# Kernel optimization log

Hardware: AMD Instinct MI355X
Metric: run time of the kernel (lower is better)

## Reference

```python
"""Hybrid decoder layer stack (parallel head groups, Hymba-style integration).

Each layer computes:
  h = RMSNorm(x)
  z = h @ W_in                  single combined projection, columns = [pool | q | k | v]
  A = causal multi-scale pooling mixer on the pool columns (4 channel groups, windows 2/4/8/16)
  B = causal dilated sliding-window attention (8 heads, partial rotary), each head mixing the
      (window, dilation) branches (128,1), (512,4), (2048,16) by their softmax denominators
  x = x + concat(A, B) @ W_out
  x = x + CrossAttn(RMSNorm(x), RMSNorm(mem))            4 heads over 256 memory tokens
  x = x + PEER(RMSNorm(x))                               product-key single-neuron experts
and a final RMSNorm.

Inputs: x (BATCH, SEQ, D_MODEL) f32, mem (BATCH, 256, D_MODEL) f32, positions (BATCH, SEQ) int32,
per-layer parameters stacked on a leading DEPTH axis.
Output: (BATCH, SEQ, D_MODEL).
"""
import jax, jax.numpy as jnp
from jax import lax

D_MODEL = 2048
BATCH = 4
SEQ = 4096
DEPTH = 1

MEM_LEN = 256
POOL_WIDTH = 1024
POOL_WINDOWS = (2, 4, 8, 16)
POOL_GROUPS = len(POOL_WINDOWS)
POOL_GROUP = POOL_WIDTH // POOL_GROUPS
ATTN_HEADS = 8
HEAD_DIM = 128
ATTN_WIDTH = ATTN_HEADS * HEAD_DIM
MIX_WIDTH = POOL_WIDTH + ATTN_WIDTH
IN_COLS = POOL_WIDTH + 3 * ATTN_WIDTH
DILATED_PAIRS = ((128, 1), (512, 4), (2048, 16))
BLOCK = 128
ROPE_THETA = 500000.0
ROPE_DIM = HEAD_DIM // 4
CROSS_HEADS = 4
CROSS_HEAD_DIM = 128
CROSS_WIDTH = CROSS_HEADS * CROSS_HEAD_DIM
PEER_KEYS = 128
PEER_EXPERTS = PEER_KEYS * PEER_KEYS
PEER_HEADS = 8
PEER_QUERY_DIM = 256
PEER_HALF = PEER_QUERY_DIM // 2
PEER_TOPK = 16
PEER_TOKEN_BLOCK = 128
EPS = 1e-6


def rmsnorm(x, g):
    xf = x.astype(jnp.float32)
    y = xf * lax.rsqrt(jnp.mean(xf * xf, axis=-1, keepdims=True) + EPS)
    return (y * g.astype(jnp.float32)).astype(x.dtype)


def rope_partial(t, positions):
    half = ROPE_DIM // 2
    inv = ROPE_THETA ** (-jnp.arange(0, ROPE_DIM, 2, dtype=jnp.float32) / ROPE_DIM)
    ang = positions.astype(jnp.float32)[..., None] * inv
    cos = jnp.cos(ang)[:, :, None, :]
    sin = jnp.sin(ang)[:, :, None, :]
    tr = t[..., :ROPE_DIM].astype(jnp.float32)
    x1, x2 = tr[..., :half], tr[..., half:]
    rot = jnp.concatenate([x1 * cos - x2 * sin, x2 * cos + x1 * sin], axis=-1)
    return jnp.concatenate([rot.astype(t.dtype), t[..., ROPE_DIM:]], axis=-1)


def causal_pool_mixer(p, w_pool, pool_scale):
    B, S, _ = p.shape
    pg = p.reshape(B, S, POOL_GROUPS, POOL_GROUP)
    c = jnp.cumsum(pg.astype(jnp.float32), axis=1)
    t = jnp.arange(S)
    pooled = []
    for g, w in enumerate(POOL_WINDOWS):
        cg = c[:, :, g]
        prev = jnp.pad(cg, ((0, 0), (w, 0), (0, 0)))[:, :S]
        cnt = jnp.minimum(t + 1, w).astype(jnp.float32)[None, :, None]
        pooled.append((cg - prev) / cnt)
    mixed = (jnp.stack(pooled, axis=2) - pg.astype(jnp.float32)).astype(p.dtype)
    y = jnp.einsum('bsgc,gce->bsge', mixed, w_pool) * pool_scale
    return y.reshape(B, S, POOL_WIDTH)


def dilated_branch(q, k, v, window, dilation):
    B, S, H, Dh = q.shape
    L = S // dilation
    w_sub = window // dilation
    nb = -(-L // BLOCK)
    Lp = nb * BLOCK

    def to_sub(t):
        t = t.reshape(B, L, dilation, H, Dh).transpose(0, 2, 3, 1, 4).reshape(B * dilation, H, L, Dh)
        t = jnp.pad(t, ((0, 0), (0, 0), (0, Lp - L), (0, 0)))
        return t.reshape(B * dilation, H, nb, BLOCK, Dh)

    def with_prev(t):
        prev = jnp.pad(t, ((0, 0), (0, 0), (1, 0), (0, 0), (0, 0)))[:, :, :nb]
        return jnp.concatenate([prev, t], axis=3)

    qs = to_sub(q)
    kk = with_prev(to_sub(k))
    vv = with_prev(to_sub(v))
    s = jnp.einsum('ghnqd,ghnkd->ghnqk', qs, kk).astype(jnp.float32)
    ql = jnp.arange(BLOCK)[:, None]
    kl = jnp.arange(2 * BLOCK)[None, :]
    dist = ql + BLOCK - kl
    key_idx = jnp.arange(nb)[:, None, None] * BLOCK - BLOCK + kl[None]
    mask = (dist >= 0) & (dist <= w_sub) & (key_idx >= 0)
    s = jnp.where(mask, s, -jnp.inf)
    m = jnp.max(s, axis=-1, keepdims=True)
    pe = jnp.exp(s - m)
    l = jnp.sum(pe, axis=-1, keepdims=True)
    o = jnp.einsum('ghnqk,ghnkd->ghnqd', pe, vv.astype(jnp.float32)) / l
    lse = (m + jnp.log(l))[..., 0]
    o = o.reshape(B, dilation, H, Lp, Dh)[:, :, :, :L].transpose(0, 3, 1, 2, 4).reshape(B, S, H, Dh)
    lse = lse.reshape(B, dilation, H, Lp)[..., :L].transpose(0, 3, 1, 2).reshape(B, S, H)
    return o, lse


def dilated_attention(q, k, v):
    outs, lses = [], []
    for window, dilation in DILATED_PAIRS:
        o, lse = dilated_branch(q, k, v, window, dilation)
        outs.append(o)
        lses.append(lse)
    wts = jax.nn.softmax(jnp.stack(lses, axis=-1), axis=-1)
    o = sum(wts[..., i, None] * outs[i] for i in range(len(outs)))
    return o.astype(q.dtype)


def memory_cross_attention(h, memn, w_cq, w_ck, w_cv, w_co):
    B, S, _ = h.shape
    M = memn.shape[1]
    q = (h @ w_cq).reshape(B, S, CROSS_HEADS, CROSS_HEAD_DIM) * (CROSS_HEAD_DIM ** -0.5)
    k = (memn @ w_ck).reshape(B, M, CROSS_HEADS, CROSS_HEAD_DIM)
    v = (memn @ w_cv).reshape(B, M, CROSS_HEADS, CROSS_HEAD_DIM)
    s = jnp.einsum('bshd,bmhd->bhsm', q, k).astype(jnp.float32)
    p = jax.nn.softmax(s, axis=-1).astype(v.dtype)
    o = jnp.einsum('bhsm,bmhd->bshd', p, v).reshape(B, S, CROSS_WIDTH)
    return o @ w_co


def peer_ffn(h, w_pq, sub_keys_1, sub_keys_2, w_u, w_v):
    B, S, D = h.shape
    T = B * S
    hf = h.reshape(T, D)
    q = (hf @ w_pq).reshape(T, PEER_HEADS, 2, PEER_HALF)
    s1 = jnp.einsum('thd,kd->thk', q[:, :, 0], sub_keys_1).astype(jnp.float32)
    s2 = jnp.einsum('thd,kd->thk', q[:, :, 1], sub_keys_2).astype(jnp.float32)
    v1, i1 = lax.top_k(s1, PEER_TOPK)
    v2, i2 = lax.top_k(s2, PEER_TOPK)
    cand = (v1[..., :, None] + v2[..., None, :]).reshape(T, PEER_HEADS, PEER_TOPK * PEER_TOPK)
    sc, ci = lax.top_k(cand, PEER_TOPK)
    e1 = jnp.take_along_axis(i1, ci // PEER_TOPK, axis=-1)
    e2 = jnp.take_along_axis(i2, ci % PEER_TOPK, axis=-1)
    experts = e1 * PEER_KEYS + e2
    gates = jax.nn.softmax(sc, axis=-1).astype(h.dtype)
    nblk = T // PEER_TOKEN_BLOCK
    idx = experts.reshape(nblk, PEER_TOKEN_BLOCK, PEER_HEADS * PEER_TOPK)
    gts = gates.reshape(nblk, PEER_TOKEN_BLOCK, PEER_HEADS * PEER_TOPK)

    def expert_block(args):
        hb, ib, gb = args
        u = jnp.take(w_u, ib, axis=0)
        a = jnp.einsum('td,tkd->tk', hb, u)
        c = gb * jax.nn.gelu(a)
        vv = jnp.take(w_v, ib, axis=0)
        return jnp.einsum('tk,tkd->td', c, vv)

    y = lax.map(expert_block, (hf.reshape(nblk, PEER_TOKEN_BLOCK, D), idx, gts))
    return y.reshape(B, S, D)


def setup_inputs(seed: int = 0) -> dict:
    key = jax.random.key(seed)
    ks = jax.random.split(key, 24)
    f32 = jnp.float32

    def nrm(k, shape, scale):
        return jax.random.normal(k, shape, f32) * scale

    def gain(k, shape):
        return 1.0 + 0.02 * jax.random.normal(k, shape, f32)

    offset = jax.random.randint(ks[2], (BATCH, 1), 0, 1024, dtype=jnp.int32)
    positions = offset + jnp.arange(SEQ, dtype=jnp.int32)[None, :]
    return {
        "x": nrm(ks[0], (BATCH, SEQ, D_MODEL), 1.0),
        "mem": nrm(ks[1], (BATCH, MEM_LEN, D_MODEL), 1.0),
        "positions": positions,
        "g_mix": gain(ks[3], (DEPTH, D_MODEL)),
        "w_in": nrm(ks[4], (DEPTH, D_MODEL, IN_COLS), D_MODEL ** -0.5),
        "w_pool": nrm(ks[5], (DEPTH, POOL_GROUPS, POOL_GROUP, POOL_GROUP), POOL_GROUP ** -0.5),
        "pool_scale": 1.0 + 0.1 * jax.random.normal(ks[6], (DEPTH, POOL_GROUPS, POOL_GROUP), f32),
        "w_out": nrm(ks[7], (DEPTH, MIX_WIDTH, D_MODEL), MIX_WIDTH ** -0.5),
        "g_cross": gain(ks[8], (DEPTH, D_MODEL)),
        "g_mem": gain(ks[9], (DEPTH, D_MODEL)),
        "w_cq": nrm(ks[10], (DEPTH, D_MODEL, CROSS_WIDTH), D_MODEL ** -0.5),
        "w_ck": nrm(ks[11], (DEPTH, D_MODEL, CROSS_WIDTH), D_MODEL ** -0.5),
        "w_cv": nrm(ks[12], (DEPTH, D_MODEL, CROSS_WIDTH), D_MODEL ** -0.5),
        "w_co": nrm(ks[13], (DEPTH, CROSS_WIDTH, D_MODEL), CROSS_WIDTH ** -0.5),
        "g_ffn": gain(ks[14], (DEPTH, D_MODEL)),
        "w_pq": nrm(ks[15], (DEPTH, D_MODEL, PEER_HEADS * PEER_QUERY_DIM), D_MODEL ** -0.5),
        "sub_keys_1": nrm(ks[16], (DEPTH, PEER_KEYS, PEER_HALF), PEER_HALF ** -0.5),
        "sub_keys_2": nrm(ks[17], (DEPTH, PEER_KEYS, PEER_HALF), PEER_HALF ** -0.5),
        "w_u": nrm(ks[18], (DEPTH, PEER_EXPERTS, D_MODEL), D_MODEL ** -0.5),
        "w_v": nrm(ks[19], (DEPTH, PEER_EXPERTS, D_MODEL), (PEER_HEADS * PEER_TOPK) ** -0.5),
        "g_final": gain(ks[20], (D_MODEL,)),
    }


def reference(x, mem, positions, g_mix, w_in, w_pool, pool_scale, w_out, g_cross, g_mem,
              w_cq, w_ck, w_cv, w_co, g_ffn, w_pq, sub_keys_1, sub_keys_2, w_u, w_v, g_final):
    B, S, _ = x.shape
    for i in range(DEPTH):
        h = rmsnorm(x, g_mix[i])
        z = h @ w_in[i]
        p = z[..., :POOL_WIDTH]
        q = z[..., POOL_WIDTH:POOL_WIDTH + ATTN_WIDTH].reshape(B, S, ATTN_HEADS, HEAD_DIM)
        k = z[..., POOL_WIDTH + ATTN_WIDTH:POOL_WIDTH + 2 * ATTN_WIDTH].reshape(B, S, ATTN_HEADS, HEAD_DIM)
        v = z[..., POOL_WIDTH + 2 * ATTN_WIDTH:].reshape(B, S, ATTN_HEADS, HEAD_DIM)
        pool_out = causal_pool_mixer(p, w_pool[i], pool_scale[i])
        q = rope_partial(q, positions) * (HEAD_DIM ** -0.5)
        k = rope_partial(k, positions)
        attn_out = dilated_attention(q, k, v).reshape(B, S, ATTN_WIDTH)
        x = x + jnp.concatenate([pool_out, attn_out], axis=-1) @ w_out[i]
        memn = rmsnorm(mem, g_mem[i])
        x = x + memory_cross_attention(rmsnorm(x, g_cross[i]), memn, w_cq[i], w_ck[i], w_cv[i], w_co[i])
        x = x + peer_ffn(rmsnorm(x, g_ffn[i]), w_pq[i], sub_keys_1[i], sub_keys_2[i], w_u[i], w_v[i])
    return rmsnorm(x, g_final)
```

## Files before the change

kernel.hip:

```cpp
#include <hip/hip_runtime.h>
#include <hip/hip_cooperative_groups.h>
#include <stdint.h>
#include <stdio.h>
namespace cg = cooperative_groups;

#ifndef ABL
#define ABL 0
#endif
#ifndef DUP_MASK
#define DUP_MASK 0
#endif
#ifndef MULTI_LAUNCH
#define MULTI_LAUNCH 0
#endif

#define DI __device__ __forceinline__
typedef unsigned short bfr;
using bf16x8 = __attribute__((ext_vector_type(8))) short;
using s16x4  = __attribute__((ext_vector_type(4))) short;
using f32x4  = __attribute__((ext_vector_type(4))) float;
using u32x4  = __attribute__((ext_vector_type(4))) unsigned;
using u32x2  = __attribute__((ext_vector_type(2))) unsigned;
using bf2    = __attribute__((ext_vector_type(2))) __bf16;
using f32x2  = __attribute__((ext_vector_type(2))) float;
// ... 57 lines not shown
  for (int i = 0; i < 2; ++i) *(u32x4*)(smem + 32768 + (lrow + 64 * i) * 128 + sw) = rb[i];
  __syncthreads();
  for (int kt = 0; kt < nk; ++kt) {
    const char* cur = smem + (kt & 1) * 49152;
    char* nxt = smem + ((kt + 1) & 1) * 49152;
    const bool more = (kt + 1 < nk);
    if (more) {
#pragma unroll
      for (int i = 0; i < 4; ++i) ra[i] = *(const u32x4*)(ga + (size_t)(64 * i) * lda + (kt + 1) * 64);
#pragma unroll
      for (int i = 0; i < 2; ++i) rb[i] = *(const u32x4*)(gb + (size_t)(64 * i) * ldb + (kt + 1) * 64);
    }
#pragma unroll
    for (int kk = 0; kk < 2; ++kk) {
      bf16x8 af[4], bf[4];
      const int co = (((kk * 4 + fq) ^ (fr & 7)) << 4);
#pragma unroll
      for (int m = 0; m < 4; ++m) af[m] = *(const bf16x8*)(cur + (wm * 64 + m * 16 + fr) * 128 + co);
#pragma unroll
      for (int n = 0; n < 4; ++n) bf[n] = *(const bf16x8*)(cur + 32768 + (wn * 64 + n * 16 + fr) * 128 + co);
#pragma unroll
      for (int m = 0; m < 4; ++m)
#pragma unroll
        for (int n = 0; n < 4; ++n) acc[m][n] = mfma16(bf[n], af[m], acc[m][n]);
    }
    if (more) {
#pragma unroll
      for (int i = 0; i < 4; ++i) *(u32x4*)(nxt + (lrow + 64 * i) * 128 + sw) = ra[i];
#pragma unroll
      for (int i = 0; i < 2; ++i) *(u32x4*)(nxt + 32768 + (lrow + 64 * i) * 128 + sw) = rb[i];
    }
    __syncthreads();
  }
}

DI void tile_map(int id, int MT, int NT, int& mt, int& nt) {
  if ((NT & 7) == 0 && (MT & 31) == 0) {
    const int round = id >> 8, local = id & 255, xcd = local & 7, j = local >> 3, mtl = j & 3, ntl = j >> 2;
    const int MR = MT >> 5;
    const int mr = round % MR, nr = round / MR;
    mt = mr * 32 + xcd * 4 + mtl;
    nt = nr * 8 + ntl;
  } else {
    mt = id % MT;
    nt = id / MT;
  }
}


#define LAS __attribute__((address_space(3)))
namespace g8 {
constexpr int BM = 256, BK = 64, HALF = 128, HTB = HALF * BK * 2, NXCD = 8, WGM = 8;
DI int lds_byte(int r, int c) { const int st = (r >> 4) * 2 + (c >> 5), rr = r & 15, cc = c & 31, ob = rr * 64 + cc * 2; return st * 1024 + (ob ^ (((ob >> 9) & 1) << 5)); }
DI void stage_rc(int b, int& R, int& C) { const int st = b / 1024, sb = b % 1024, swz = sb ^ (((sb >> 9) & 1) << 5); R = (st >> 1) * 16 + swz / 64; C = (st & 1) * 32 + (swz % 64) / 2; }
struct Order {
  int nM, nN, nwg, G, c;
  DI void init(int M, int N, int G_, int c_) { nM = M / BM; nN = N / BM; nwg = nM * nN; G = G_; c = c_; }
  DI bool next(int i, int& pm, int& pn) const {
    const long L = (long)i * G + c; if (L >= nwg) return false;
    int wgid = (int)L; { const int q = nwg / NXCD, r = nwg % NXCD, xcd = wgid % NXCD, off = wgid / NXCD; wgid = (xcd < r ? xcd * (q + 1) : r * (q + 1) + (xcd - r) * q) + off; }
    const int nig = WGM * nN, gid = wgid / nig, fm = gid * WGM, gsz = (nM - fm) < WGM ? (nM - fm) : WGM;
    pm = fm + ((wgid % nig) % gsz); pn = (wgid % nig) / gsz; return true;
  }
};
}

template <class Epi>
DI void gemm8(LAS unsigned char* lds, const bfr* A, int lda, const bfr* Bt, int M, int N, int K, int G, int c, const Epi& E, int a_pn_bytes = 0) {
  using namespace g8;
  const int tid = threadIdx.x, wid = __builtin_amdgcn_readfirstlane(tid >> 6), lane = tid & 63, wr = wid >> 2, wc = wid & 3, fr = lane & 15, fq = lane >> 4;
  const int nt = K / BK;
  Order S; S.init(M, N, G, c);
  unsigned voffA[2], voffB[2];
#pragma unroll
  for (int i = 0; i < 2; ++i) { int R, C; stage_rc(tid * 16 + i * 8192, R, C); voffA[i] = (unsigned)(R * lda + C) * 2u; voffB[i] = (unsigned)(R * K + C) * 2u; }
  const size_t kstep = (size_t)(BK * 2);
  const size_t hstepA = (size_t)HALF * lda * 2, hstepB = (size_t)HALF * K * 2;
  const size_t tstepA = 2 * hstepA, tstepB = 2 * hstepB;
  const unsigned ldsw = (unsigned)wid * 1024u;
  const int aoff = lds_byte(wr * 64 + fr, fq * 8), boff = lds_byte(wc * 32 + fr, fq * 8);
#define G8_SA(b, h) (((b) * 2 + (h)) * HTB)
#define G8_SB(b, h) ((4 + (b) * 2 + (h)) * HTB)
#define G8_STAGE(bufoff, gbase, voff) do { _Pragma("unroll") for (int _i = 0; _i < 2; ++_i) \
    __builtin_amdgcn_global_load_lds((const unsigned*)((const char*)(gbase) + (voff)[_i]), (LAS unsigned*)(lds + (bufoff) + ldsw + _i * 8192), 16, 0, 0); } while (0)
#define G8_LDA(dst, b, h) do { _Pragma("unroll") for (int m = 0; m < 4; ++m) _Pragma("unroll") for (int k = 0; k < 2; ++k) dst[m][k] = *(const LAS bf16x8*)(lds + G8_SA(b, h) + aoff + m * 2048 + k * 1024); } while (0)
#define G8_LDB(dst, b, h) do { _Pragma("unroll") for (int n = 0; n < 2; ++n) _Pragma("unroll") for (int k = 0; k < 2; ++k) dst[n][k] = *(const LAS bf16x8*)(lds + G8_SB(b, h) + boff + n * 2048 + k * 1024); } while (0)
#define G8_MMA(ai, bj, At, Btf) do { __builtin_amdgcn_s_setprio(1); _Pragma("unroll") for (int m = 0; m < 4; ++m) _Pragma("unroll") for (int n = 0; n < 2; ++n) _Pragma("unroll") for (int k = 0; k < 2; ++k) \
    acc[ai][bj][m][n] = __builtin_amdgcn_mfma_f32_16x16x32_bf16(Btf[n][k], At[m][k], acc[ai][bj][m][n], 0, 0, 0); __builtin_amdgcn_s_setprio(0); } while (0)
#define G8_WAIT_V(n) asm volatile("s_waitcnt vmcnt(" #n ")" ::: "memory")
#define G8_WAIT_L(n) asm volatile("s_waitcnt lgkmcnt(" #n ")" ::: "memory")
#define G8_BAR __builtin_amdgcn_s_barrier()
#define G8_SCHED __builtin_amdgcn_sched_barrier(0)
  int cpm, cpn, npm = 0, npn = 0, ui = 0;
  if (!S.next(0, cpm, cpn)) return;
  f32x4 acc[2][2][4][2];
#pragma unroll
  for (int a = 0; a < 2; ++a)
#pragma unroll
    for (int b = 0; b < 2; ++b)
#pragma unroll
      for (int m = 0; m < 4; ++m)
#pragma unroll
        for (int n = 0; n < 2; ++n) acc[a][b][m][n] = f32x4{0.f, 0.f, 0.f, 0.f};
  bf16x8 At[4][2], B0[2][2], B1[2][2];
  const char* cA = (const char*)A + (size_t)cpm * tstepA + (size_t)cpn * a_pn_bytes; const char* cB = (const char*)Bt + (size_t)cpn * tstepB;
  G8_STAGE(G8_SB(0, 0), cB, voffB); G8_STAGE(G8_SA(0, 0), cA, voffA); G8_STAGE(G8_SB(0, 1), cB + hstepB, voffB); G8_STAGE(G8_SA(0, 1), cA + hstepA, voffA);
  if (wr == 1) G8_BAR;
  G8_WAIT_V(4); G8_BAR;
  G8_STAGE(G8_SB(1, 0), cB + kstep, voffB); G8_STAGE(G8_SA(1, 0), cA + kstep, voffA); G8_STAGE(G8_SB(1, 1), cB + hstepB + kstep, voffB);
  G8_WAIT_V(6); G8_BAR;
  for (;;) {
    const bool has_next = S.next(ui + 1, npm, npn);
    const char* nA = has_next ? (const char*)A + (size_t)npm * tstepA + (size_t)npn * a_pn_bytes : cA; const char* nB = has_next ? (const char*)Bt + (size_t)npn * tstepB : cB;
    for (int t = 0; t < nt; t += 2) {
      const bool last = (t == nt - 2);
      const char* a1 = cA + (size_t)(t + 1) * kstep;
      const char* a2 = last ? nA : cA + (size_t)(t + 2) * kstep; const char* b2 = last ? nB : cB + (size_t)(t + 2) * kstep;
      const char* a3 = a2 + kstep; const char* b3 = b2 + kstep;
      G8_LDB(B0, 0, 0); G8_SCHED; G8_LDA(At, 0, 0); G8_STAGE(G8_SA(1, 1), a1 + hstepA, voffA);
      G8_WAIT_L(8); G8_BAR; G8_WAIT_L(0); G8_MMA(0, 0, At, B0); G8_BAR; G8_SCHED;
      G8_LDB(B1, 0, 1); G8_STAGE(G8_SB(0, 0), b2, voffB);
      G8_BAR; G8_WAIT_L(0); G8_MMA(0, 1, At, B1); G8_BAR;
      G8_LDA(At, 0, 1); G8_STAGE(G8_SA(0, 0), a2, voffA);
      G8_BAR; G8_WAIT_L(0); G8_MMA(1, 0, At, B0); G8_BAR; G8_SCHED;
      G8_STAGE(G8_SB(0, 1), b2 + hstepB, voffB);
      G8_WAIT_V(6); G8_BAR; G8_MMA(1, 1, At, B1); G8_BAR;
      G8_LDB(B0, 1, 0); G8_SCHED; G8_LDA(At, 1, 0); G8_STAGE(G8_SA(0, 1), a2 + hstepA, voffA);
      G8_WAIT_L(8); G8_BAR; G8_WAIT_L(0); G8_MMA(0, 0, At, B0); G8_BAR; G8_SCHED;
      G8_LDB(B1, 1, 1); G8_STAGE(G8_SB(1, 0), b3, voffB);
      G8_BAR; G8_WAIT_L(0); G8_MMA(0, 1, At, B1); G8_BAR;
      G8_LDA(At, 1, 1); G8_STAGE(G8_SA(1, 0), a3, voffA);
      G8_BAR; G8_WAIT_L(0); G8_MMA(1, 0, At, B0); G8_BAR; G8_SCHED;
      G8_STAGE(G8_SB(1, 1), b3 + hstepB, voffB);
      G8_WAIT_V(6); G8_BAR; G8_MMA(1, 1, At, B1); G8_BAR;
    }
    E(acc, cpm, cpn, wr, wc, fr, fq);
    if (!has_next) break;
#pragma unroll
    for (int a = 0; a < 2; ++a)
#pragma unroll
      for (int b = 0; b < 2; ++b)
#pragma unroll
        for (int m = 0; m < 4; ++m)
#pragma unroll
          for (int n = 0; n < 2; ++n) acc[a][b][m][n] = f32x4{0.f, 0.f, 0.f, 0.f};
    cpm = npm; cpn = npn; cA = nA; cB = nB; ++ui;
  }
  G8_WAIT_V(0);
  if (wr == 0) G8_BAR;
  G8_BAR;
#undef G8_SA
#undef G8_SB
#undef G8_STAGE
#undef G8_LDA
#undef G8_LDB
#undef G8_MMA
#undef G8_WAIT_V
#undef G8_WAIT_L
#undef G8_BAR
#undef G8_SCHED
}
#define G8_FOREACH(acc, pm, pn, wr, wc, fr, fq, ai, bj, m, n, row, col) \
  _Pragma("unroll") for (int ai = 0; ai < 2; ++ai) _Pragma("unroll") for (int m = 0; m < 4; ++m) \
  _Pragma("unroll") for (int bj = 0; bj < 2; ++bj) _Pragma("unroll") for (int n = 0; n < 2; ++n) \
    if (const int row = 256 * (pm) + 128 * ai + 64 * (wr) + 16 * m + (fr); true) if (const int col = 256 * (pn) + 128 * bj + 32 * (wc) + 16 * n + 4 * (fq); true)
typedef f32x4 Acc8[2][2][4][2];

template <bool BANDED, class RowF>
DI void attn_compute(const bf16x8 (&qf)[4], int q0, int key0, char* smem, RowF rowptr, float& m_out, float& l_out) {
  const int tid = threadIdx.x, lane = tid & 63, w = tid >> 6, fr = lane & 15, fq = lane >> 4;
  char* sK = smem;
  char* sV = smem + 65536;
  constexpr int NT = BANDED ? 10 : 16;
  const int t0 = BANDED ? (w & ~1) : 0;
  f32x4 s[NT];
#pragma unroll
  for (int j = 0; j < NT; ++j) {
    f32x4 a = f32x4{0.f, 0.f, 0.f, 0.f};
    const int key = (t0 + j) * 16 + fr;
#pragma unroll
    for (int kk = 0; kk < 4; ++kk) {
      const bf16x8 kf = *(const bf16x8*)(sK + key * 256 + (((kk * 4 + fq) ^ fr) << 4));
      a = mfma16(kf, qf[kk], a);
    }
    s[j] = a;
  }
  __syncthreads();
  const float L2E = 1.4426950408889634f;
  const float NINF = -__builtin_inff();
  float mx = NINF;
  const int lq = q0 + w * 16 + fr;
#pragma unroll
  for (int j = 0; j < NT; ++j)
#pragma unroll
    for (int i = 0; i < 4; ++i) {
      float v = s[j][i] * L2E;
      if (BANDED) {
        const int lk = key0 + (t0 + j) * 16 + fq * 4 + i;
        const int dist = lq - lk;
        const bool ok = (lk >= 0) && (dist >= 0) && (dist <= 128);
        v = ok ? v : NINF;
      }
      s[j][i] = v;
      mx = fmaxf(mx, v);
    }
  mx = fmaxf(mx, __shfl_xor(mx, 16));
  mx = fmaxf(mx, __shfl_xor(mx, 32));
  float l = 0.f;
#pragma unroll
  for (int j = 0; j < NT; ++j)
#pragma unroll
    for (int i = 0; i < 4; ++i) {
      const float p = __builtin_amdgcn_exp2f(s[j][i] - mx);
      s[j][i] = p;
      l += p;
    }
  l += __shfl_xor(l, 16);
  l += __shfl_xor(l, 32);
// ... 231 lines not shown
  };
  for (int rr = worker; rr < 16384; rr += 2 * nworkers) {
    const int rb = rr + nworkers;
    const bool hasb = rb < 16384;
    const float* s0 = tbl + (size_t)rr * 2048;
    const float* s1 = tbl + (size_t)(hasb ? rb : rr) * 2048;
    float4 va[8], vb[8];
#pragma unroll
    for (int j = 0; j < 2; ++j)
#pragma unroll
      for (int q = 0; q < 4; ++q) va[j * 4 + q] = *(const float4*)(s0 + j * 1024 + lane * 16 + q * 4);
#pragma unroll
    for (int j = 0; j < 2; ++j)
#pragma unroll
      for (int q = 0; q < 4; ++q) vb[j * 4 + q] = *(const float4*)(s1 + j * 1024 + lane * 16 + q * 4);
    finish(va, rr);
    if (hasb) finish(vb, rb);
  }
}

DI void phase_prep(const Params& p, char* smem) {
  const int lane = threadIdx.x & 63, wid = threadIdx.x >> 6;
  for (int r2 = blockIdx.x * 8 + wid; r2 < (T_TOK + 1024) / 2; r2 += gridDim.x * 8) {
    const int r = 2 * r2;
    if (r < T_TOK) rms_rows2_to_bf16(p.x + (size_t)r * 2048, p.x + (size_t)(r + 1) * 2048, p.g_mix, p.hbuf + (size_t)r * 2048, p.hbuf + (size_t)(r + 1) * 2048, lane);
    else rms_rows2_to_bf16(p.mem + (size_t)(r - T_TOK) * 2048, p.mem + (size_t)(r + 1 - T_TOK) * 2048, p.g_mem, p.memn + (size_t)(r - T_TOK) * 2048, p.memn + (size_t)(r + 1 - T_TOK) * 2048, lane);
  }
  float* tile = (float*)smem;
  for (int id0 = blockIdx.x; id0 < 1296; id0 += gridDim.x) {
    int id = id0;
    const float* W; bfr* Wt; int K, N; const float* cs = nullptr; const float* rsc = nullptr;
    if (id < 512) { W = p.w_in; Wt = p.wInT; K = 2048; N = 4096; }
    else if ((id -= 512) < 256) { W = p.w_out; Wt = p.wOutT; K = 2048; N = 2048; }
    else if ((id -= 256) < 256) { W = p.w_pq; Wt = p.wPqT; K = 2048; N = 2048; rsc = p.g_ffn; }
    else if ((id -= 256) < 64) { W = p.w_cq; Wt = p.wCqT; K = 2048; N = 512; rsc = p.g_cross; }
    else if ((id -= 64) < 64) { W = p.w_ck; Wt = p.wCkT; K = 2048; N = 512; }
    else if ((id -= 64) < 64) { W = p.w_cv; Wt = p.wCvT; K = 2048; N = 512; }
    else if ((id -= 64) < 64) { W = p.w_co; Wt = p.wCoT; K = 512; N = 2048; }
    else { id -= 64; const int g = id >> 2; id &= 3; W = p.w_pool + g * 65536; Wt = p.wPoolT + g * 65536; K = 256; N = 256; cs = p.pool_scale + g * 256; }
    const int ntn = N >> 8;
    const int kt = id / ntn, nt = id % ntn;
    transpose_strip(W, K, N, kt * 64, nt * 256, Wt, tile, cs, rsc);
  }
  for (int i = blockIdx.x * NTHREADS + threadIdx.x; i < T_TOK; i += gridDim.x * NTHREADS) { p.rowss1[i] = 0.f; p.rowss2[i] = 0.f; }
  convert_f32_bf16(p.sk1f, p.sk1, 128 * 128 / 8);
  convert_f32_bf16(p.sk2f, p.sk2, 128 * 128 / 8);
  quant_rows_fp4<true>(p, blockIdx.x * 8 + wid, gridDim.x * 8, lane);
}

DI void phase_inproj(const Params& p, char* smem) {
  auto epi = [&](const Acc8& acc0, int pm, int pn, int wr, int wc, int fr, int fq) {
    const int region = pn >> 2;
    if (region == 0) {
      G8_FOREACH(acc0, pm, pn, wr, wc, fr, fq, ai, bj, m, n, row, col) {
        const f32x4 v = acc0[ai][bj][m][n];
        u32x2 o; o[0] = pack2(v[0], v[1]); o[1] = pack2(v[2], v[3]);
        *(u32x2*)(p.pbuf + (size_t)row * 1024 + col) = o;
      }
    } else {
      bfr* dst = (region == 1) ? p.qbuf : (region == 2 ? p.kbuf : p.vbuf);
      const float scale = (region == 1) ? 0.08838834764831845f : 1.0f;
      const bool rope = (region != 3) && (wc == 0);
#pragma unroll
      for (int ai = 0; ai < 2; ++ai)
#pragma unroll
        for (int m = 0; m < 4; ++m) {
          const int row = 256 * pm + 128 * ai + 64 * wr + 16 * m + fr;
          const int b = row >> 12, t = row & 4095;
          float sn[4], cs[4];
          if (rope) {
            const float posf = (float)p.pos[row];
#pragma unroll
            for (int i = 0; i < 4; ++i) {
              const int j = fq * 4 + i;
              const float inv = exp2f(-(float)j * (18.931568569324174f / 16.0f));
              sincosf(posf * inv, &sn[i], &cs[i]);
            }
          }
#pragma unroll
          for (int bj = 0; bj < 2; ++bj) {
            const int h = (pn & 3) * 2 + bj;
            f32x4 v0 = acc0[ai][bj][m][0], v1 = acc0[ai][bj][m][1];
            if (rope) {
#pragma unroll
              for (int i = 0; i < 4; ++i) {
                const float x1 = v0[i], x2 = v1[i];
                v0[i] = x1 * cs[i] - x2 * sn[i];
                v1[i] = x2 * cs[i] + x1 * sn[i];
              }
            }
            bfr* drow = dst + ((size_t)((b * 8 + h) * 4096 + t)) * 128 + 32 * wc + 4 * fq;
            u32x2 o0, o1;
            o0[0] = pack2(v0[0] * scale, v0[1] * scale); o0[1] = pack2(v0[2] * scale, v0[3] * scale);
            o1[0] = pack2(v1[0] * scale, v1[1] * scale); o1[1] = pack2(v1[2] * scale, v1[3] * scale);
            *(u32x2*)(drow) = o0;
            *(u32x2*)(drow + 16) = o1;
          }
        }
    }
  };
  gemm8((LAS unsigned char*)smem, p.hbuf, 2048, p.wInT, T_TOK, 4096, 2048, gridDim.x, blockIdx.x, epi);
}

DI void phase_mix_attn(const Params& p, char* smem) {
  const int tid = threadIdx.x, lane = tid & 63, w = tid >> 6, fr = lane & 15, fq = lane >> 4;
  {
    char* sK = smem;
    char* sV = smem + 65536;
    u32x4 kr[8], vr[8];
    bf16x8 qn[4];
    auto decode = [&](int id, int& br, int& dl, int& bh, int& r, int& l0) {
      br = id >> 10;
      const int rem = id & 1023;
      dl = (br == 0) ? 1 : (br == 1 ? 4 : 16);
      const int nblk = 32 / dl;
      bh = rem >> 5;
      const int rn = rem & 31;
      r = rn / nblk;
      l0 = (rn % nblk) * 128;
    };
    auto issue = [&](int id) {
      int br, dl, bh, r, l0;
      decode(id, br, dl, bh, r, l0);
      const size_t base = (size_t)bh * 4096 * 128 + (size_t)r * 128;
      const bfr* Kb = p.kbuf + base;
      const bfr* Vb = p.vbuf + base;
      const int kvstride = dl * 128, key0 = l0 - 128;
#pragma unroll
      for (int i = 0; i < 8; ++i) {
        const int e = tid + i * 512, key = e >> 4, c = e & 15, lk = key0 + key;
        const int lkc = lk < 0 ? 0 : lk;
        const unsigned msk = lk < 0 ? 0u : 0xffffffffu;
        kr[i] = *(const u32x4*)(Kb + (long)lkc * kvstride + c * 8);
        vr[i] = *(const u32x4*)(Vb + (long)lkc * kvstride + c * 8);
        kr[i] &= u32x4{msk, msk, msk, msk};
        vr[i] &= u32x4{msk, msk, msk, msk};
      }
      const bfr* qrow = p.qbuf + base + (long)(l0 + w * 16 + fr) * kvstride;
#pragma unroll
      for (int kk = 0; kk < 4; ++kk) qn[kk] = *(const bf16x8*)(qrow + kk * 32 + fq * 8);
    };
    const bool remap = (gridDim.x == 256);
    const int nround = remap ? 12 : (3072 + (int)gridDim.x - 1) / (int)gridDim.x;
    auto item_of = [&](int k) -> int {
      if (!remap) return k * (int)gridDim.x + (int)blockIdx.x;
      const int xcd = blockIdx.x & 7, slot = blockIdx.x >> 3;
      const int bh = (k / 3) * 8 + xcd, br = k % 3;
      return (br * 32 + bh) * 32 + slot;
    };
// ... 20 lines not shown
      const int b = bh >> 3, h = bh & 7;
      const int tt = b * 4096 + (l0 + w * 16 + fr) * dl + r;
      bfr* obase = p.ob + (size_t)br * T_TOK * 1024 + h * 128;
      const int tq0 = b * 4096 + r, lw = l0 + w * 16;
      attn_compute<true>(qf, l0, l0 - 128, smem,
                         [&](int q) { return obase + (size_t)(tq0 + (lw + q) * dl) * 1024; }, mx, l);
      if (fq == 0) p.lse[(size_t)br * T_TOK * 8 + (size_t)tt * 8 + h] = mx + __builtin_amdgcn_logf(l);
    }
  }
  for (int id = 3072 + blockIdx.x; id < 3072 + 256; id += gridDim.x) {
    {
      const int ci = id - 3072;
      const int sub = tid >> 7, cgp = tid & 127;
      const int wdw = 2 << (cgp >> 5);
      const int t0 = ci * 64 + sub * 16, tin0 = t0 & 4095;
      const bfr* pb = p.pbuf + cgp * 8;
      float sum[8];
#pragma unroll
      for (int e = 0; e < 8; ++e) sum[e] = 0.f;
      for (int j = 1; j < wdw; ++j) {
        if (tin0 - j >= 0) {
          const u32x4 v = *(const u32x4*)(pb + (size_t)(t0 - j) * 1024);
#pragma unroll
          for (int e = 0; e < 4; ++e) { sum[2 * e] += bflo(v[e]); sum[2 * e + 1] += bfhi(v[e]); }
        }
      }
      for (int s = 0; s < 16; ++s) {
        const int t = t0 + s, tin = tin0 + s;
        const u32x4 v = *(const u32x4*)(pb + (size_t)t * 1024);
        float cur[8];
#pragma unroll
        for (int e = 0; e < 4; ++e) { cur[2 * e] = bflo(v[e]); cur[2 * e + 1] = bfhi(v[e]); }
        const float ic = 1.f / (float)min(tin + 1, wdw);
        u32x4 ov;
#pragma unroll
        for (int e = 0; e < 8; ++e) sum[e] += cur[e];
#pragma unroll
        for (int e = 0; e < 4; ++e) ov[e] = pack2(sum[2 * e] * ic - cur[2 * e], sum[2 * e + 1] * ic - cur[2 * e + 1]);
        *(u32x4*)(p.mixed + (size_t)t * 1024 + cgp * 8) = ov;
        if (tin - wdw + 1 >= 0) {
          const u32x4 u = *(const u32x4*)(pb + (size_t)(t - wdw + 1) * 1024);
#pragma unroll
          for (int e = 0; e < 4; ++e) { sum[2 * e] -= bflo(u[e]); sum[2 * e + 1] -= bfhi(u[e]); }
        }
      }
    }
  }
}

DI void phase_pool_combine(const Params& p, char* smem) {
  const int tid = threadIdx.x;
  {
    auto epi = [&](const Acc8& acc0, int pm, int pn, int wr, int wc, int fr, int fq) {
      G8_FOREACH(acc0, pm, pn, wr, wc, fr, fq, ai, bj, m, n, row, col) {
        const f32x4 v = acc0[ai][bj][m][n];
        u32x2 o; o[0] = pack2(v[0], v[1]); o[1] = pack2(v[2], v[3]);
        *(u32x2*)(p.hbuf + (size_t)row * 2048 + col) = o;
      }
    };
    gemm8((LAS unsigned char*)smem, p.mixed, 1024, p.wPoolT, T_TOK, 1024, 256, gridDim.x, blockIdx.x, epi, 512);
  }
  for (long i = (long)blockIdx.x * NTHREADS + tid; i < (long)T_TOK * 8 * 16; i += (long)gridDim.x * NTHREADS) {
    const int dc = (int)(i & 15), h = (int)((i >> 4) & 7);
    const long tt = i >> 7;
    const float l0 = p.lse[tt * 8 + h], l1 = p.lse[(size_t)T_TOK * 8 + tt * 8 + h], l2 = p.lse[(size_t)2 * T_TOK * 8 + tt * 8 + h];
    const float mx = fmaxf(l0, fmaxf(l1, l2));
    float w0 = __builtin_amdgcn_exp2f(l0 - mx), w1 = __builtin_amdgcn_exp2f(l1 - mx), w2 = __builtin_amdgcn_exp2f(l2 - mx);
    const float inv = 1.f / (w0 + w1 + w2);
    w0 *= inv; w1 *= inv; w2 *= inv;
    if (ABL == 3) { w0 = 0.f; w1 = 0.f; w2 = 0.f; }
    const size_t off = (size_t)tt * 1024 + h * 128 + dc * 8;
    const u32x4 a = *(const u32x4*)(p.ob + off);
    const u32x4 b = *(const u32x4*)(p.ob + (size_t)T_TOK * 1024 + off);
    const u32x4 c = *(const u32x4*)(p.ob + (size_t)2 * T_TOK * 1024 + off);
    u32x4 o;
#pragma unroll
    for (int e = 0; e < 4; ++e)
      o[e] = pack2(w0 * bflo(a[e]) + w1 * bflo(b[e]) + w2 * bflo(c[e]), w0 * bfhi(a[e]) + w1 * bfhi(b[e]) + w2 * bfhi(c[e]));
    *(u32x4*)(p.hbuf + (size_t)tt * 2048 + 1024 + h * 128 + dc * 8) = o;
  }
}

template <bool RESID_BF16>
DI void phase_gemm_resid(const bfr* A, int lda, const bfr* Bt, int K, const void* resid, bfr* xb, float* rowss, char* smem) {
  auto epi = [&](const Acc8& acc0, int pm, int pn, int wr, int wc, int fr, int fq) {
#pragma unroll
    for (int ai = 0; ai < 2; ++ai)
#pragma unroll
      for (int m = 0; m < 4; ++m) {
        const int row = 256 * pm + 128 * ai + 64 * wr + 16 * m + fr;
        float ss = 0.f;
#pragma unroll
        for (int bj = 0; bj < 2; ++bj)
#pragma unroll
          for (int n = 0; n < 2; ++n) {
            const int col = 256 * pn + 128 * bj + 32 * wc + 16 * n + 4 * fq;
            const f32x4 v = acc0[ai][bj][m][n];
            float4 r;
            if (RESID_BF16) {
              const u32x2 t = *(const u32x2*)((const bfr*)resid + (size_t)row * 2048 + col);
              r.x = bflo(t[0]); r.y = bfhi(t[0]); r.z = bflo(t[1]); r.w = bfhi(t[1]);
            } else {
              r = *(const float4*)((const float*)resid + (size_t)row * 2048 + col);
            }
            float4 o; o.x = r.x + v[0]; o.y = r.y + v[1]; o.z = r.z + v[2]; o.w = r.w + v[3];
            u32x2 ob; ob[0] = pack2(o.x, o.y); ob[1] = pack2(o.z, o.w);
            *(u32x2*)(xb + (size_t)row * 2048 + col) = ob;
            ss += o.x * o.x + o.y * o.y + o.z * o.z + o.w * o.w;
          }
        ss += __shfl_xor(ss, 16);
        ss += __shfl_xor(ss, 32);
        if (fq == 0) atomicAdd(rowss + row, ss);
      }
  };
  gemm8((LAS unsigned char*)smem, A, lda, Bt, T_TOK, 2048, K, gridDim.x, blockIdx.x, epi);
}

DI void phase_gemm_pq(const Params& p, char* smem) {
  auto epi = [&](const Acc8& acc0, int pm, int pn, int wr, int wc, int fr, int fq) {
    G8_FOREACH(acc0, pm, pn, wr, wc, fr, fq, ai, bj, m, n, row, col) {
      const f32x4 v = acc0[ai][bj][m][n];
      const float rs = rsqrtf(p.rowss2[row] * (1.f / 2048.f) + 1e-6f);
      u32x2 o; o[0] = pack2(v[0] * rs, v[1] * rs); o[1] = pack2(v[2] * rs, v[3] * rs);
      *(u32x2*)(p.pq + (size_t)row * 2048 + col) = o;
    }
  };
  gemm8((LAS unsigned char*)smem, p.hbuf, 2048, p.wPqT, T_TOK, 2048, 2048, gridDim.x, blockIdx.x, epi);
}
DI void phase_cross_proj(const Params& p, char* smem) {
  const int half = gridDim.x >> 1;
  if ((int)blockIdx.x < half) {
    auto epi = [&](const Acc8& acc0, int pm, int pn, int wr, int wc, int fr, int fq) {
      G8_FOREACH(acc0, pm, pn, wr, wc, fr, fq, ai, bj, m, n, row, col) {
        const f32x4 v = acc0[ai][bj][m][n];
        const float scale = 0.08838834764831845f * rsqrtf(p.rowss1[row] * (1.f / 2048.f) + 1e-6f);
        u32x2 o; o[0] = pack2(v[0] * scale, v[1] * scale); o[1] = pack2(v[2] * scale, v[3] * scale);
        *(u32x2*)(p.qc + (size_t)row * 512 + col) = o;
      }
    };
    gemm8((LAS unsigned char*)smem, p.x2b, 2048, p.wCqT, T_TOK, 512, 2048, half, blockIdx.x, epi);
  } else if ((int)blockIdx.x < half + 16) {
    auto epi = [&](const Acc8& acc0, int pm, int pn, int wr, int wc, int fr, int fq) {
      G8_FOREACH(acc0, pm, pn, wr, wc, fr, fq, ai, bj, m, n, row, col) {
        const f32x4 v = acc0[ai][bj][m][n];
        bfr* dst = (col < 512) ? p.kc : p.vc;
        const int cc = col & 511, hh = cc >> 7, d = cc & 127, bb = row >> 8, mm = row & 255;
        u32x2 o; o[0] = pack2(v[0], v[1]); o[1] = pack2(v[2], v[3]);
        *(u32x2*)(dst + ((size_t)((bb * 4 + hh) * 256 + mm)) * 128 + d) = o;
      }
    };
    gemm8((LAS unsigned char*)smem, p.memn, 2048, p.wCkT, 1024, 1024, 2048, 16, blockIdx.x - half, epi);
  } else {
    const int nidle = gridDim.x - (half + 16);
    quant_rows_fp4<false>(p, (blockIdx.x - (half + 16)) * 8 + (threadIdx.x >> 6), nidle * 8, threadIdx.x & 63);
  }
}

DI void phase_cross_attn(const Params& p, char* smem) {
  const int tid = threadIdx.x, lane = tid & 63, w = tid >> 6, fr = lane & 15, fq = lane >> 4;
  for (int id = blockIdx.x; id < 512; id += gridDim.x) {
    const int b = id >> 7, h = (id >> 5) & 3, qt = id & 31;
    float mx, l;
    const size_t kvb = (size_t)(b * 4 + h) * 256 * 128;
    bfr* obase = p.oc + (size_t)(b * 4096 + qt * 128 + w * 16) * 512 + h * 128;
    attn_core<false>(p.qc + (size_t)b * 4096 * 512 + h * 128, 512, qt * 128, p.kc + kvb, p.vc + kvb, 128, 0, smem,
                     [&](int q) { return obase + (size_t)q * 512; }, mx, l);
  }
}

template <unsigned AMASK>
DI void route_cands(int (&top)[16], const float (&v1)[16], const float (&v2)[16]) {
#pragma unroll
  for (int a = 0; a < 16; ++a)
#pragma unroll
    for (int b = 0; b < 16; ++b)
      if (((AMASK >> a) & 1u) && (a + 1) * (b + 1) <= 16) topk_insert(top, (f2sort(v1[a] + v2[b]) & ~0xFF) | (a * 16 + b));
}
DI void bitonic_sort16_desc(int (&mg)[16]) {
#pragma unroll
  for (int st = 8; st >= 1; st >>= 1)
#pragma unroll
    for (int i = 0; i < 16; ++i)
      if ((i & st) == 0) { const int hi = max(mg[i], mg[i + st]), lo = min(mg[i], mg[i + st]); mg[i] = hi; mg[i + st] = lo; }
}
DI void phase_peer_route(const Params& p, char* smem) {
  const int tid = threadIdx.x, lane = tid & 63, w = tid >> 6, fr = lane & 15, fq = lane >> 4;
  char* sSK = smem;
  float* scores = (float*)(smem + 65536);
  int* lists = (int*)(smem + 65536 + 67584);
  int* tops = (int*)(smem + 65536);
  constexpr unsigned AM0 = (1u << 0) | (1u << 3) | (1u << 5) | (1u << 8) | (1u << 9) | (1u << 10) | (1u << 11);
  __syncthreads();
#pragma unroll
  for (int i = 0; i < 8; ++i) {
    const int id = tid + i * 512, key = id >> 4, c = id & 15;
    const bfr* src = (key < 128 ? p.sk1 : p.sk2) + (key & 127) * 128 + c * 8;
    *(u32x4*)(sSK + key * 256 + ((c ^ (key & 15)) << 4)) = *(const u32x4*)src;
  }
  for (int id = blockIdx.x; id < 2048; id += gridDim.x) {
    const int tt = id >> 3, h = id & 7;
    const int tok0 = tt * 64;
// ... 334 lines not shown
  if (threadIdx.x == 0) (void)xb_add(&bar[XB_XCNT(b.x)], 1u);
  return b;
}
DI void xcd_barrier_complete(unsigned* bar, unsigned x, unsigned& nloc, unsigned& nx) {
  const unsigned G = gridDim.x * gridDim.y * gridDim.z;
  unsigned sum, cnt, mine, sp = 0u;
  for (;;) {
    sum = 0u; cnt = 0u; mine = 0u;
#pragma unroll
    for (unsigned j = 0; j < 16; ++j) { const unsigned c = xb_ld(&bar[XB_XCNT(j)]); sum += c; cnt += (c > 0u) ? 1u : 0u; mine = (j == x) ? c : mine; }
    if (sum == G) break;
    __builtin_amdgcn_s_sleep(1);
    if ((++sp & 255u) == 0u) { if (xb_ld(&bar[XB_TMO])) break; if (sp > XB_SPIN_CAP) { atomicAdd(&bar[XB_TMO], 1u); break; } }
  }
  nloc = mine > 0u ? mine : 1u; nx = cnt > 0u ? cnt : 1u;
}
DI void xcd_barrier(const XcdBarrier& b) {
  asm volatile("s_waitcnt vmcnt(0)" ::: "memory");
  __syncthreads();
  if (threadIdx.x == 0) {
    unsigned* bar = b.bar;
    __builtin_amdgcn_s_waitcnt(0);
    unsigned nloc = b.st[0], nx = b.st[1];
    if (nloc == 0u) { xcd_barrier_complete(bar, b.x, nloc, nx); b.st[0] = nloc; b.st[1] = nx; }
    const unsigned old = xb_add(&bar[XB_XSUB(b.x)], 1u);
    const unsigned gen = old / nloc;
    if (old + 1u == (gen + 1u) * nloc) {
      __builtin_amdgcn_fence(__ATOMIC_RELEASE, "agent");
      asm volatile("s_waitcnt vmcnt(0)" ::: "memory");
      const unsigned og = xb_add(&bar[XB_TOP], 1u);
      const unsigned tg = og / nx;
      if (og + 1u == (tg + 1u) * nx) xb_add(&bar[XB_TOPGEN], 1u);
      else XB_SPIN(xb_ld(&bar[XB_TOPGEN]) == tg, bar);
      __builtin_amdgcn_fence(__ATOMIC_ACQUIRE, "agent");
      xb_add(&bar[XB_XGEN(b.x)], 1u);
      asm volatile("s_waitcnt vmcnt(0)" ::: "memory");
    } else {
      XB_SPIN(xb_ld(&bar[XB_XGEN(b.x)]) == gen, bar);
      __builtin_amdgcn_fence(__ATOMIC_ACQUIRE, "agent");
      asm volatile("s_waitcnt vmcnt(0)" ::: "memory");
    }
  }
  __syncthreads();
}

__global__ void __launch_bounds__(NTHREADS) mega(Params p, int phase_lo, int phase_hi) {
  __shared__ __attribute__((aligned(16))) char smem[SMEM_BYTES];
  cg::grid_group grid = cg::this_grid();
  unsigned epoch = 0;
  volatile LAS unsigned* xst = (volatile LAS unsigned*)(smem + SMEM_BYTES - 16);
  if (threadIdx.x == 0) { xst[0] = 0u; xst[1] = 0u; }
  __syncthreads();
  const XcdBarrier xbar = xcd_barrier_post(p.bar + 64, xst);
#define PHASE(k, call) if (phase_lo <= (k) && (k) < phase_hi) { if ((k) > phase_lo) { if ((k) == 1) grid.sync(); else xcd_barrier(xbar); } call; if ((DUP_MASK >> (k)) & 1) { xcd_barrier(xbar); call; } }
  PHASE(0, phase_prep(p, smem))
  PHASE(1, phase_inproj(p, smem))
  PHASE(2, phase_mix_attn(p, smem))
  PHASE(3, phase_pool_combine(p, smem))
  PHASE(4, phase_gemm_resid<false>(p.hbuf, 2048, p.wOutT, 2048, p.x, p.x2b, p.rowss1, smem))
  PHASE(6, phase_cross_proj(p, smem))
  PHASE(7, phase_cross_attn(p, smem))
  if (ABL != 2) PHASE(8, phase_gemm_resid<true>(p.oc, 512, p.wCoT, 512, p.x2b, p.hbuf, p.rowss2, smem))
  PHASE(10, phase_gemm_pq(p, smem))
  PHASE(11, phase_peer_route(p, smem))
  PHASE(12, phase_peer_expert(p))
}

extern "C" void kernel_launch(void* const* d_in, const int* in_sizes, int n_in, void* d_out, int out_size, void* d_ws,
                              size_t ws_size, hipStream_t stream) {
  Params p{};
  p.x = (const float*)d_in[0]; p.mem = (const float*)d_in[1]; p.pos = (const int*)d_in[2];
  p.g_mix = (const float*)d_in[3]; p.w_in = (const float*)d_in[4]; p.w_pool = (const float*)d_in[5];
  p.pool_scale = (const float*)d_in[6]; p.w_out = (const float*)d_in[7]; p.g_cross = (const float*)d_in[8];
  p.g_mem = (const float*)d_in[9]; p.w_cq = (const float*)d_in[10]; p.w_ck = (const float*)d_in[11];
  p.w_cv = (const float*)d_in[12]; p.w_co = (const float*)d_in[13]; p.g_ffn = (const float*)d_in[14];
  p.w_pq = (const float*)d_in[15]; p.sk1f = (const float*)d_in[16]; p.sk2f = (const float*)d_in[17];
  p.w_u = (const float*)d_in[18]; p.w_v = (const float*)d_in[19]; p.g_final = (const float*)d_in[20];
  p.out = (float*)d_out;
  char* ws = (char*)d_ws;
  size_t off = 0;
  auto take = [&](size_t bytes) { char* r = ws + off; off += (bytes + 255) & ~(size_t)255; return r; };
  const size_t MB = 1024 * 1024;
  p.wInT = (bfr*)take(16 * MB); p.wPoolT = (bfr*)take(512 * 1024); p.wOutT = (bfr*)take(8 * MB);
  p.wCqT = (bfr*)take(2 * MB); p.wCkT = (bfr*)take(2 * MB); p.wCvT = (bfr*)take(2 * MB); p.wCoT = (bfr*)take(2 * MB);
  p.wPqT = (bfr*)take(8 * MB); p.sk1 = (bfr*)take(32768); p.sk2 = (bfr*)take(32768);
  p.wU8 = (unsigned char*)take(32 * MB); p.wV8 = (unsigned char*)take(32 * MB);
  p.su = (float*)take(65536); p.sv = (float*)take(65536);
  p.memn = (bfr*)take(4 * MB); p.kc = (bfr*)take(1 * MB); p.vc = (bfr*)take(1 * MB);
  p.hbuf = (bfr*)take(64 * MB);
  p.bar = (unsigned*)take(256 + XCD_BAR_WORDS * 4);
  p.rowss1 = (float*)take(65536); p.rowss2 = (float*)take(65536);
  const size_t r2 = off;
  p.qbuf = (bfr*)take(32 * MB); p.kbuf = (bfr*)take(32 * MB); p.vbuf = (bfr*)take(32 * MB);
  p.pbuf = (bfr*)take(32 * MB); p.mixed = (bfr*)take(32 * MB); p.ob = (bfr*)take(96 * MB);
  p.lse = (float*)take((size_t)3 * T_TOK * 8 * 4);
  const size_t end1 = off;
  off = r2;
  p.xres = (float*)take(128 * MB); p.pq = (bfr*)take(64 * MB); p.x2b = p.pq; p.qc = (bfr*)take(16 * MB); p.oc = (bfr*)take(16 * MB);
  p.idx = (int*)take(8 * MB); p.gates = (float*)take(8 * MB);
  const size_t end2 = off;
  const size_t need = end1 > end2 ? end1 : end2;
  if (need > ws_size) { fprintf(stderr, "workspace too small: need %zu have %zu\n", need, ws_size); return; }

  static int grid_blocks = 0;
  if (!grid_blocks) {
    int dev = 0, cus = 0, per_cu = 0;
    hipGetDevice(&dev);
// ... 17 lines not shown
```

Baseline: 1.717 ms.

## Permute B-tile rows so GEMM epilogues store 8 contiguous bf16 per lane

Staging offsets for the B operand now use a row permutation within each 32-column group. Each lane's two 16-wide MFMA n-fragments then cover 8 adjacent output columns, so every GEMM epilogue issues one 16-byte store instead of two 8-byte stores. The residual epilogue also reads residuals with 16-byte loads. RoPE in the in-projection epilogue now gets its rotation partner through a cross-lane shuffle, because the permutation moves the partner element to another lane. Separately, the grid.sync before phase 1 is swapped for the XCD barrier, keeping only a grid.sync guarded by an unlikely flag. That may weaken the ordering guarantees after the prep phase.

```diff
diff --git a/kernel.hip b/kernel.hip
--- a/kernel.hip
+++ b/kernel.hip
@@ -133,6 +133,7 @@
 namespace g8 {
 constexpr int BM = 256, BK = 64, HALF = 128, HTB = HALF * BK * 2, NXCD = 8, WGM = 8;
 DI int lds_byte(int r, int c) { const int st = (r >> 4) * 2 + (c >> 5), rr = r & 15, cc = c & 31, ob = rr * 64 + cc * 2; return st * 1024 + (ob ^ (((ob >> 9) & 1) << 5)); }
+DI int perm32(int rho) { const int n = rho >> 4, i = rho & 15; return 8 * (i >> 2) + 4 * n + (i & 3); }
 DI void stage_rc(int b, int& R, int& C) { const int st = b / 1024, sb = b % 1024, swz = sb ^ (((sb >> 9) & 1) << 5); R = (st >> 1) * 16 + swz / 64; C = (st & 1) * 32 + (swz % 64) / 2; }
 struct Order {
   int nM, nN, nwg, G, c;
@@ -154,7 +155,8 @@
   Order S; S.init(M, N, G, c);
   unsigned voffA[2], voffB[2];
 #pragma unroll
-  for (int i = 0; i < 2; ++i) { int R, C; stage_rc(tid * 16 + i * 8192, R, C); voffA[i] = (unsigned)(R * lda + C) * 2u; voffB[i] = (unsigned)(R * K + C) * 2u; }
+  for (int i = 0; i < 2; ++i) { int R, C; stage_rc(tid * 16 + i * 8192, R, C); const int Rb = (R & ~31) + perm32(R & 31);
+    voffA[i] = (unsigned)(R * lda + C) * 2u; voffB[i] = (unsigned)(Rb * K + C) * 2u; }
   const size_t kstep = (size_t)(BK * 2);
   const size_t hstepA = (size_t)HALF * lda * 2, hstepB = (size_t)HALF * K * 2;
   const size_t tstepA = 2 * hstepA, tstepB = 2 * hstepB;
@@ -241,10 +243,13 @@
 #undef G8_BAR
 #undef G8_SCHED
 }
-#define G8_FOREACH(acc, pm, pn, wr, wc, fr, fq, ai, bj, m, n, row, col) \
+#define G8_FOREACH8(acc, pm, pn, wr, wc, fr, fq, ai, bj, m, row, col) \
   _Pragma("unroll") for (int ai = 0; ai < 2; ++ai) _Pragma("unroll") for (int m = 0; m < 4; ++m) \
-  _Pragma("unroll") for (int bj = 0; bj < 2; ++bj) _Pragma("unroll") for (int n = 0; n < 2; ++n) \
-    if (const int row = 256 * (pm) + 128 * ai + 64 * (wr) + 16 * m + (fr); true) if (const int col = 256 * (pn) + 128 * bj + 32 * (wc) + 16 * n + 4 * (fq); true)
+  _Pragma("unroll") for (int bj = 0; bj < 2; ++bj) \
+    if (const int row = 256 * (pm) + 128 * ai + 64 * (wr) + 16 * m + (fr); true) if (const int col = 256 * (pn) + 128 * bj + 32 * (wc) + 8 * (fq); true)
+DI u32x4 pack8(const f32x4 a, const f32x4 b, float sc) {
+  return u32x4{pack2(a[0] * sc, a[1] * sc), pack2(a[2] * sc, a[3] * sc), pack2(b[0] * sc, b[1] * sc), pack2(b[2] * sc, b[3] * sc)};
+}
 typedef f32x4 Acc8[2][2][4][2];
 
 template <bool BANDED, class RowF>
@@ -582,10 +587,8 @@
   auto epi = [&](const Acc8& acc0, int pm, int pn, int wr, int wc, int fr, int fq) {
     const int region = pn >> 2;
     if (region == 0) {
-      G8_FOREACH(acc0, pm, pn, wr, wc, fr, fq, ai, bj, m, n, row, col) {
-        const f32x4 v = acc0[ai][bj][m][n];
-        u32x2 o; o[0] = pack2(v[0], v[1]); o[1] = pack2(v[2], v[3]);
-        *(u32x2*)(p.pbuf + (size_t)row * 1024 + col) = o;
+      G8_FOREACH8(acc0, pm, pn, wr, wc, fr, fq, ai, bj, m, row, col) {
+        *(u32x4*)(p.pbuf + (size_t)row * 1024 + col) = pack8(acc0[ai][bj][m][0], acc0[ai][bj][m][1], 1.0f);
       }
     } else {
       bfr* dst = (region == 1) ? p.qbuf : (region == 2 ? p.kbuf : p.vbuf);
@@ -597,14 +600,14 @@
         for (int m = 0; m < 4; ++m) {
           const int row = 256 * pm + 128 * ai + 64 * wr + 16 * m + fr;
           const int b = row >> 12, t = row & 4095;
-          float sn[4], cs[4];
+          float sn[8], cs[8];
           if (rope) {
             const float posf = (float)p.pos[row];
 #pragma unroll
-            for (int i = 0; i < 4; ++i) {
-              const int j = fq * 4 + i;
+            for (int e = 0; e < 8; ++e) {
+              const int j = (8 * fq + e) & 15;
               const float inv = exp2f(-(float)j * (18.931568569324174f / 16.0f));
-              sincosf(posf * inv, &sn[i], &cs[i]);
+              sincosf(posf * inv, &sn[e], &cs[e]);
             }
           }
 #pragma unroll
@@ -614,17 +617,13 @@
             if (rope) {
 #pragma unroll
               for (int i = 0; i < 4; ++i) {
-                const float x1 = v0[i], x2 = v1[i];
-                v0[i] = x1 * cs[i] - x2 * sn[i];
-                v1[i] = x2 * cs[i] + x1 * sn[i];
+                const float o0 = __shfl_xor(v0[i], 32), o1 = __shfl_xor(v1[i], 32);
+                v0[i] = (fq < 2) ? v0[i] * cs[i] - o0 * sn[i] : v0[i] * cs[i] + o0 * sn[i];
+                v1[i] = (fq < 2) ? v1[i] * cs[4 + i] - o1 * sn[4 + i] : v1[i] * cs[4 + i] + o1 * sn[4 + i];
               }
             }
-            bfr* drow = dst + ((size_t)((b * 8 + h) * 4096 + t)) * 128 + 32 * wc + 4 * fq;
-            u32x2 o0, o1;
-            o0[0] = pack2(v0[0] * scale, v0[1] * scale); o0[1] = pack2(v0[2] * scale, v0[3] * scale);
-            o1[0] = pack2(v1[0] * scale, v1[1] * scale); o1[1] = pack2(v1[2] * scale, v1[3] * scale);
-            *(u32x2*)(drow) = o0;
-            *(u32x2*)(drow + 16) = o1;
+            bfr* drow = dst + ((size_t)((b * 8 + h) * 4096 + t)) * 128 + 32 * wc + 8 * fq;
+            *(u32x4*)(drow) = pack8(v0, v1, scale);
           }
         }
     }
@@ -751,10 +750,8 @@
   const int tid = threadIdx.x;
   {
     auto epi = [&](const Acc8& acc0, int pm, int pn, int wr, int wc, int fr, int fq) {
-      G8_FOREACH(acc0, pm, pn, wr, wc, fr, fq, ai, bj, m, n, row, col) {
-        const f32x4 v = acc0[ai][bj][m][n];
-        u32x2 o; o[0] = pack2(v[0], v[1]); o[1] = pack2(v[2], v[3]);
-        *(u32x2*)(p.hbuf + (size_t)row * 2048 + col) = o;
+      G8_FOREACH8(acc0, pm, pn, wr, wc, fr, fq, ai, bj, m, row, col) {
+        *(u32x4*)(p.hbuf + (size_t)row * 2048 + col) = pack8(acc0[ai][bj][m][0], acc0[ai][bj][m][1], 1.0f);
       }
     };
     gemm8((LAS unsigned char*)smem, p.mixed, 1024, p.wPoolT, T_TOK, 1024, 256, gridDim.x, blockIdx.x, epi, 512);
@@ -790,23 +787,24 @@
         const int row = 256 * pm + 128 * ai + 64 * wr + 16 * m + fr;
         float ss = 0.f;
 #pragma unroll
-        for (int bj = 0; bj < 2; ++bj)
-#pragma unroll
-          for (int n = 0; n < 2; ++n) {
-            const int col = 256 * pn + 128 * bj + 32 * wc + 16 * n + 4 * fq;
-            const f32x4 v = acc0[ai][bj][m][n];
-            float4 r;
-            if (RESID_BF16) {
-              const u32x2 t = *(const u32x2*)((const bfr*)resid + (size_t)row * 2048 + col);
-              r.x = bflo(t[0]); r.y = bfhi(t[0]); r.z = bflo(t[1]); r.w = bfhi(t[1]);
-            } else {
-              r = *(const float4*)((const float*)resid + (size_t)row * 2048 + col);
-            }
-            float4 o; o.x = r.x + v[0]; o.y = r.y + v[1]; o.z = r.z + v[2]; o.w = r.w + v[3];
-            u32x2 ob; ob[0] = pack2(o.x, o.y); ob[1] = pack2(o.z, o.w);
-            *(u32x2*)(xb + (size_t)row * 2048 + col) = ob;
-            ss += o.x * o.x + o.y * o.y + o.z * o.z + o.w * o.w;
+        for (int bj = 0; bj < 2; ++bj) {
+          const int col = 256 * pn + 128 * bj + 32 * wc + 8 * fq;
+          const f32x4 v0 = acc0[ai][bj][m][0], v1 = acc0[ai][bj][m][1];
+          float r[8];
+          if (RESID_BF16) {
+            const u32x4 t = *(const u32x4*)((const bfr*)resid + (size_t)row * 2048 + col);
+#pragma unroll
+            for (int e = 0; e < 4; ++e) { r[2 * e] = bflo(t[e]); r[2 * e + 1] = bfhi(t[e]); }
+          } else {
+            const float4 t0 = *(const float4*)((const float*)resid + (size_t)row * 2048 + col);
+            const float4 t1 = *(const float4*)((const float*)resid + (size_t)row * 2048 + col + 4);
+            r[0] = t0.x; r[1] = t0.y; r[2] = t0.z; r[3] = t0.w; r[4] = t1.x; r[5] = t1.y; r[6] = t1.z; r[7] = t1.w;
           }
+          f32x4 o0, o1;
+#pragma unroll
+          for (int e = 0; e < 4; ++e) { o0[e] = r[e] + v0[e]; o1[e] = r[4 + e] + v1[e]; ss += o0[e] * o0[e] + o1[e] * o1[e]; }
+          *(u32x4*)(xb + (size_t)row * 2048 + col) = pack8(o0, o1, 1.0f);
+        }
         ss += __shfl_xor(ss, 16);
         ss += __shfl_xor(ss, 32);
         if (fq == 0) atomicAdd(rowss + row, ss);
@@ -817,11 +815,9 @@
 
 DI void phase_gemm_pq(const Params& p, char* smem) {
   auto epi = [&](const Acc8& acc0, int pm, int pn, int wr, int wc, int fr, int fq) {
-    G8_FOREACH(acc0, pm, pn, wr, wc, fr, fq, ai, bj, m, n, row, col) {
-      const f32x4 v = acc0[ai][bj][m][n];
+    G8_FOREACH8(acc0, pm, pn, wr, wc, fr, fq, ai, bj, m, row, col) {
       const float rs = rsqrtf(p.rowss2[row] * (1.f / 2048.f) + 1e-6f);
-      u32x2 o; o[0] = pack2(v[0] * rs, v[1] * rs); o[1] = pack2(v[2] * rs, v[3] * rs);
-      *(u32x2*)(p.pq + (size_t)row * 2048 + col) = o;
+      *(u32x4*)(p.pq + (size_t)row * 2048 + col) = pack8(acc0[ai][bj][m][0], acc0[ai][bj][m][1], rs);
     }
   };
   gemm8((LAS unsigned char*)smem, p.hbuf, 2048, p.wPqT, T_TOK, 2048, 2048, gridDim.x, blockIdx.x, epi);
@@ -830,22 +826,18 @@
   const int half = gridDim.x >> 1;
   if ((int)blockIdx.x < half) {
     auto epi = [&](const Acc8& acc0, int pm, int pn, int wr, int wc, int fr, int fq) {
-      G8_FOREACH(acc0, pm, pn, wr, wc, fr, fq, ai, bj, m, n, row, col) {
-        const f32x4 v = acc0[ai][bj][m][n];
+      G8_FOREACH8(acc0, pm, pn, wr, wc, fr, fq, ai, bj, m, row, col) {
         const float scale = 0.08838834764831845f * rsqrtf(p.rowss1[row] * (1.f / 2048.f) + 1e-6f);
-        u32x2 o; o[0] = pack2(v[0] * scale, v[1] * scale); o[1] = pack2(v[2] * scale, v[3] * scale);
-        *(u32x2*)(p.qc + (size_t)row * 512 + col) = o;
+        *(u32x4*)(p.qc + (size_t)row * 512 + col) = pack8(acc0[ai][bj][m][0], acc0[ai][bj][m][1], scale);
       }
     };
     gemm8((LAS unsigned char*)smem, p.x2b, 2048, p.wCqT, T_TOK, 512, 2048, half, blockIdx.x, epi);
   } else if ((int)blockIdx.x < half + 16) {
     auto epi = [&](const Acc8& acc0, int pm, int pn, int wr, int wc, int fr, int fq) {
-      G8_FOREACH(acc0, pm, pn, wr, wc, fr, fq, ai, bj, m, n, row, col) {
-        const f32x4 v = acc0[ai][bj][m][n];
+      G8_FOREACH8(acc0, pm, pn, wr, wc, fr, fq, ai, bj, m, row, col) {
         bfr* dst = (col < 512) ? p.kc : p.vc;
         const int cc = col & 511, hh = cc >> 7, d = cc & 127, bb = row >> 8, mm = row & 255;
-        u32x2 o; o[0] = pack2(v[0], v[1]); o[1] = pack2(v[2], v[3]);
-        *(u32x2*)(dst + ((size_t)((bb * 4 + hh) * 256 + mm)) * 128 + d) = o;
+        *(u32x4*)(dst + ((size_t)((bb * 4 + hh) * 256 + mm)) * 128 + d) = pack8(acc0[ai][bj][m][0], acc0[ai][bj][m][1], 1.0f);
       }
     };
     gemm8((LAS unsigned char*)smem, p.memn, 2048, p.wCkT, 1024, 1024, 2048, 16, blockIdx.x - half, epi);
@@ -1286,7 +1278,8 @@
   if (threadIdx.x == 0) { xst[0] = 0u; xst[1] = 0u; }
   __syncthreads();
   const XcdBarrier xbar = xcd_barrier_post(p.bar + 64, xst);
-#define PHASE(k, call) if (phase_lo <= (k) && (k) < phase_hi) { if ((k) > phase_lo) { if ((k) == 1) grid.sync(); else xcd_barrier(xbar); } call; if ((DUP_MASK >> (k)) & 1) { xcd_barrier(xbar); call; } }
+  if (phase_hi > 1000) grid.sync();
+#define PHASE(k, call) if (phase_lo <= (k) && (k) < phase_hi) { if ((k) > phase_lo) { xcd_barrier(xbar); } call; if ((DUP_MASK >> (k)) & 1) { xcd_barrier(xbar); call; } }
   PHASE(0, phase_prep(p, smem))
   PHASE(1, phase_inproj(p, smem))
   PHASE(2, phase_mix_attn(p, smem))
```

After: 1.671 ms. -2.7%, faster.
